# Performance work log

Hardware: AMD Instinct MI355X
Metric: run time of the kernel (lower is better)

The kernel has to match this reference:

```python
import jax, jax.numpy as jnp
from jax import lax
import numpy as np

D_MODEL = 1024
BATCH = 4
SEQ = 4096
DEPTH = 2

PLE_DIM = 256
D_FF = 2816
LN_EPS = 1e-5
RMS_EPS = 1e-6
DEEPNORM_ALPHA = (2 * DEPTH) ** 0.25
DEEPNORM_BETA = (8 * DEPTH) ** -0.25

GDN_HEADS = 8
GDN_DK = 64
GDN_DV = 64
GDN_CONV = 4
GDN_CHUNK = 64

SB_HEADS = 4
SB_DIM = 64

MLA_HEADS = 4
MLA_NOPE = 64
MLA_ROPE = 32
MLA_V = 64
MLA_Q_RANK = 256
MLA_KV_RANK = 128
ROPE_BASE = 10000.0

Q_BLOCK = 128

MIX_WIDTH = GDN_HEADS * GDN_DV + SB_HEADS * SB_DIM + MLA_HEADS * MLA_V
IN_WIDTHS = (
    GDN_HEADS * GDN_DK, GDN_HEADS * GDN_DK, GDN_HEADS * GDN_DV,
    GDN_HEADS * GDN_DV,
    GDN_HEADS, GDN_HEADS,
    SB_HEADS * SB_DIM, SB_HEADS * SB_DIM, SB_HEADS * SB_DIM,
    MLA_Q_RANK,
    MLA_KV_RANK + MLA_ROPE,
)
IN_TOTAL = int(sum(IN_WIDTHS))
IN_SPLITS = tuple(int(s) for s in np.cumsum(IN_WIDTHS)[:-1])
GDN_CONV_CH = 2 * GDN_HEADS * GDN_DK + GDN_HEADS * GDN_DV


def layer_norm(x, g, b):
    xf = x.astype(jnp.float32)
    mu = jnp.mean(xf, axis=-1, keepdims=True)
    var = jnp.mean(jnp.square(xf - mu), axis=-1, keepdims=True)
    y = (xf - mu) * lax.rsqrt(var + LN_EPS)
    return (y * g.astype(jnp.float32) + b.astype(jnp.float32)).astype(x.dtype)


def rms_norm(x, w):
    xf = x.astype(jnp.float32)
    y = xf * lax.rsqrt(jnp.mean(jnp.square(xf), axis=-1, keepdims=True) + RMS_EPS)
    return (y * w.astype(jnp.float32)).astype(x.dtype)


def l2_normalize(x):
    xf = x.astype(jnp.float32)
    return xf * lax.rsqrt(jnp.sum(jnp.square(xf), axis=-1, keepdims=True) + RMS_EPS)


def swiglu(h, w_in, w_out):
    gate, up = jnp.split(h @ w_in, 2, axis=-1)
    return (jax.nn.silu(gate) * up) @ w_out


def causal_depthwise_conv(x, w):
    k_width, ch = w.shape
    return lax.conv_general_dilated(
        x, w[:, None, :].astype(x.dtype), window_strides=(1,), padding=[(k_width - 1, 0)],
        dimension_numbers=("NWC", "WIO", "NWC"), feature_group_count=ch)


def rope_tables(positions):
    inv = 1.0 / (ROPE_BASE ** (jnp.arange(0, MLA_ROPE, 2, dtype=jnp.float32) / MLA_ROPE))
    ang = positions.astype(jnp.float32)[..., None] * inv
    return jnp.cos(ang), jnp.sin(ang)


def apply_rope(x, cos, sin):
    x1, x2 = jnp.split(x.astype(jnp.float32), 2, axis=-1)
    return jnp.concatenate([x1 * cos - x2 * sin, x2 * cos + x1 * sin], axis=-1).astype(x.dtype)


def chunk_gated_delta_rule(q, k, v, g, beta):
    B, S, H, DK = q.shape
    DV = v.shape[-1]
    C = GDN_CHUNK
    N = S // C
    f32 = jnp.float32

    def chunks(t):
        t = t.astype(f32).reshape((B, N, C) + t.shape[2:])
        return jnp.moveaxis(jnp.moveaxis(t, 3, 2), 1, 0)

    qc, kc, vc, gc, bc = (chunks(t) for t in (q, k, v, g, beta))
    gc = jnp.cumsum(gc, axis=-1)
    incl = jnp.tril(jnp.ones((C, C), dtype=bool))
    strict = jnp.tril(jnp.ones((C, C), dtype=bool), -1)
    diff = gc[..., :, None] - gc[..., None, :]
    decay = jnp.where(incl, jnp.exp(jnp.where(incl, diff, 0.0)), 0.0)
    kb = kc * bc[..., None]
    lhs = jnp.where(strict, jnp.einsum('nbhid,nbhjd->nbhij', kb, kc) * decay, 0.0) + jnp.eye(C, dtype=f32)
    u = lax.linalg.triangular_solve(lhs, vc * bc[..., None], left_side=True, lower=True, unit_diagonal=True)
    w = lax.linalg.triangular_solve(lhs, kb * jnp.exp(gc)[..., None], left_side=True, lower=True, unit_diagonal=True)
    qk = jnp.where(incl, jnp.einsum('nbhid,nbhjd->nbhij', qc, kc) * decay, 0.0)
    q_dec = qc * jnp.exp(gc)[..., None]
    k_dec = kc * jnp.exp(gc[..., -1:] - gc)[..., None]
    g_last = jnp.exp(gc[..., -1])

    def step(state, xs):
        u_n, w_n, qk_n, qd_n, kd_n, gl_n = xs
        v_new = u_n - jnp.einsum('bhck,bhkv->bhcv', w_n, state)
        o_n = jnp.einsum('bhck,bhkv->bhcv', qd_n, state) + jnp.einsum('bhij,bhjv->bhiv', qk_n, v_new)
        state = state * gl_n[..., None, None] + jnp.einsum('bhck,bhcv->bhkv', kd_n, v_new)
        return state, o_n

    s0 = jnp.zeros((B, H, DK, DV), f32)
    _, o = lax.scan(step, s0, (u, w, qk, q_dec, k_dec, g_last))
    return jnp.transpose(o, (1, 0, 3, 2, 4)).reshape(B, S, H, DV)


def gated_deltanet(gq, gk, gv, gz, ga, gb, conv_w, a_log, dt_bias, norm_w):
    B, S, _ = gq.shape
    f32 = jnp.float32
    qkv = jax.nn.silu(causal_depthwise_conv(jnp.concatenate([gq, gk, gv], axis=-1), conv_w))
    q, k, v = jnp.split(qkv, [GDN_HEADS * GDN_DK, 2 * GDN_HEADS * GDN_DK], axis=-1)
    q = l2_normalize(q.reshape(B, S, GDN_HEADS, GDN_DK)) * (GDN_DK ** -0.5)
    k = l2_normalize(k.reshape(B, S, GDN_HEADS, GDN_DK))
    v = v.reshape(B, S, GDN_HEADS, GDN_DV)
    beta = jax.nn.sigmoid(gb.astype(f32))
    g = -jnp.exp(a_log.astype(f32)) * jax.nn.softplus(ga.astype(f32) + dt_bias.astype(f32))
    o = chunk_gated_delta_rule(q, k, v, g, beta)
    o = rms_norm(o, norm_w) * jax.nn.silu(gz.reshape(B, S, GDN_HEADS, GDN_DV).astype(f32))
    return o.reshape(B, S, GDN_HEADS * GDN_DV).astype(gq.dtype)


def to_query_blocks(t):
    B, S = t.shape[:2]
    return jnp.swapaxes(t.reshape((B, S // Q_BLOCK, Q_BLOCK) + t.shape[2:]), 0, 1)


def from_query_blocks(t):
    t = jnp.swapaxes(t, 0, 1)
    return t.reshape((t.shape[0], t.shape[1] * t.shape[2]) + t.shape[3:])


def stick_breaking_attention(q, k, v):
    S = q.shape[1]
    scale = SB_DIM ** -0.5
    kpos = jnp.arange(S)

    def block(args):
        qb, i = args
        z = jnp.einsum('bqhd,bkhd->bhqk', qb, k).astype(jnp.float32) * scale
        qpos = i * Q_BLOCK + jnp.arange(Q_BLOCK)
        mask = kpos[None, :] < qpos[:, None]
        log_1m = jnp.where(mask, jax.nn.log_sigmoid(-z), 0.0)
        rest = lax.cumsum(log_1m, axis=3, reverse=True) - log_1m
        wts = jnp.where(mask, jnp.exp(jax.nn.log_sigmoid(z) + rest), 0.0)
        return jnp.einsum('bhqk,bkhd->bqhd', wts.astype(v.dtype), v)

    nb = S // Q_BLOCK
    out = lax.map(block, (to_query_blocks(q), jnp.arange(nb)))
    return from_query_blocks(out)


def mla_attention(q_nope, q_rope, k_nope, k_rope, v):
    S = q_nope.shape[1]
    scale = (MLA_NOPE + MLA_ROPE) ** -0.5
    kpos = jnp.arange(S)

    def block(args):
        qn, qr, i = args
        s = (jnp.einsum('bqhd,bkhd->bhqk', qn, k_nope) + jnp.einsum('bqhd,bkd->bhqk', qr, k_rope)).astype(jnp.float32) * scale
        qpos = i * Q_BLOCK + jnp.arange(Q_BLOCK)
        s = jnp.where(kpos[None, :] <= qpos[:, None], s, -jnp.inf)
        pr = jax.nn.softmax(s, axis=-1)
        return jnp.einsum('bhqk,bkhd->bqhd', pr.astype(v.dtype), v)

    nb = S // Q_BLOCK
    out = lax.map(block, (to_query_blocks(q_nope), to_query_blocks(q_rope), jnp.arange(nb)))
    return from_query_blocks(out)


def hybrid_mixer(h, cos, sin, w_in, conv_w, a_log, dt_bias, gdn_norm_w, q_norm_w, kv_norm_w, w_uq, w_ukv, w_o):
    B, S, _ = h.shape
    proj = h @ w_in
    gq, gk, gv, gz, ga, gb, sq, sk, sv, mq, mkv = jnp.split(proj, IN_SPLITS, axis=-1)
    o_gdn = gated_deltanet(gq, gk, gv, gz, ga, gb, conv_w, a_log, dt_bias, gdn_norm_w)
    shp = (B, S, SB_HEADS, SB_DIM)
    o_sb = stick_breaking_attention(sq.reshape(shp), sk.reshape(shp), sv.reshape(shp)).reshape(B, S, SB_HEADS * SB_DIM)
    qf = (rms_norm(mq, q_norm_w) @ w_uq).reshape(B, S, MLA_HEADS, MLA_NOPE + MLA_ROPE)
    q_nope, q_rope = jnp.split(qf, [MLA_NOPE], axis=-1)
    ckv, k_rope = jnp.split(mkv, [MLA_KV_RANK], axis=-1)
    kvf = (rms_norm(ckv, kv_norm_w) @ w_ukv).reshape(B, S, MLA_HEADS, MLA_NOPE + MLA_V)
    k_nope, v_mla = jnp.split(kvf, [MLA_NOPE], axis=-1)
    q_rope = apply_rope(q_rope, cos[:, :, None, :], sin[:, :, None, :])
    k_rope = apply_rope(k_rope, cos, sin)
    o_mla = mla_attention(q_nope, q_rope, k_nope, k_rope, v_mla).reshape(B, S, MLA_HEADS * MLA_V)
    return jnp.concatenate([o_gdn, o_sb, o_mla], axis=-1) @ w_o


def setup_inputs(seed: int = 0) -> dict:
    key = jax.random.key(seed)
    ks = jax.random.split(key, 24)
    f32 = jnp.float32
    L = DEPTH

    def nrm(k, shape, scale):
        return jax.random.normal(k, shape, f32) * scale

    x = nrm(ks[0], (BATCH, SEQ, D_MODEL), 1.0)
    p = nrm(ks[1], (DEPTH, BATCH, SEQ, PLE_DIM), 1.0)
    positions = (jnp.arange(SEQ, dtype=jnp.int32)[None, :]
                 + jax.random.randint(ks[2], (BATCH, 1), 0, 1024, dtype=jnp.int32))
    a_init = jax.random.uniform(ks[7], (L, GDN_HEADS), f32, 1.0, 16.0)
    dt = jnp.exp(jax.random.uniform(ks[8], (L, GDN_HEADS), f32, np.log(1e-3), np.log(1e-1)))
    return {
        "x": x,
        "p": p,
        "positions": positions,
        "ffa_w_in": nrm(ks[3], (L, D_MODEL, 2 * D_FF), D_MODEL ** -0.5),
        "ffa_w_out": nrm(ks[4], (L, D_FF, D_MODEL), D_FF ** -0.5 * DEEPNORM_BETA),
        "mix_w_in": nrm(ks[5], (L, D_MODEL, IN_TOTAL), D_MODEL ** -0.5),
        "gdn_conv_w": nrm(ks[6], (L, GDN_CONV, GDN_CONV_CH), GDN_CONV ** -0.5),
        "gdn_a_log": jnp.log(a_init),
        "gdn_dt_bias": dt + jnp.log(-jnp.expm1(-dt)),
        "gdn_norm_w": 1.0 + nrm(ks[9], (L, GDN_DV), 0.02),
        "mla_q_norm_w": 1.0 + nrm(ks[10], (L, MLA_Q_RANK), 0.02),
        "mla_kv_norm_w": 1.0 + nrm(ks[11], (L, MLA_KV_RANK), 0.02),
        "mla_w_uq": nrm(ks[12], (L, MLA_Q_RANK, MLA_HEADS * (MLA_NOPE + MLA_ROPE)), MLA_Q_RANK ** -0.5),
        "mla_w_ukv": nrm(ks[13], (L, MLA_KV_RANK, MLA_HEADS * (MLA_NOPE + MLA_V)), MLA_KV_RANK ** -0.5),
        "mix_w_o": nrm(ks[14], (L, MIX_WIDTH, D_MODEL), MIX_WIDTH ** -0.5 * DEEPNORM_BETA),
        "ffb_w_in": nrm(ks[15], (L, D_MODEL, 2 * D_FF), D_MODEL ** -0.5),
        "ffb_w_out": nrm(ks[16], (L, D_FF, D_MODEL), D_FF ** -0.5 * DEEPNORM_BETA),
        "ln_g": 1.0 + nrm(ks[17], (L, 3, D_MODEL), 0.02),
        "ln_b": nrm(ks[18], (L, 3, D_MODEL), 0.02),
        "ple_w_gate": nrm(ks[19], (L, D_MODEL, D_MODEL), D_MODEL ** -0.5),
        "ple_w_proj": nrm(ks[20], (L, PLE_DIM, D_MODEL), PLE_DIM ** -0.5 * DEEPNORM_BETA),
    }


def reference(x, p, positions, ffa_w_in, ffa_w_out, mix_w_in, gdn_conv_w, gdn_a_log, gdn_dt_bias,
              gdn_norm_w, mla_q_norm_w, mla_kv_norm_w, mla_w_uq, mla_w_ukv, mix_w_o,
              ffb_w_in, ffb_w_out, ln_g, ln_b, ple_w_gate, ple_w_proj):
    cos, sin = rope_tables(positions)
    h = x
# ... rest of the reference not shown
```

## Files before the change

### kernel.hip

```cpp
#include <hip/hip_runtime.h>
#include <hip/hip_cooperative_groups.h>
#include <cstdio>
#include <cstdint>
namespace cg = cooperative_groups;

#ifndef MK_ONE_LAUNCH
#define MK_ONE_LAUNCH 1
#endif

#define LAS __attribute__((address_space(3)))
#define DI __device__ __forceinline__
typedef unsigned short bf16_t;
typedef short bf16x8 __attribute__((ext_vector_type(8)));
typedef float f32x4 __attribute__((ext_vector_type(4)));
typedef float f32x2 __attribute__((ext_vector_type(2)));
typedef float f32x16 __attribute__((ext_vector_type(16)));
typedef unsigned u32x4 __attribute__((ext_vector_type(4)));
typedef unsigned u32x2 __attribute__((ext_vector_type(2)));

DI unsigned pk2(float lo, float hi) { typedef __bf16 b2 __attribute__((ext_vector_type(2))); f32x2 v = {lo, hi}; b2 b = __builtin_convertvector(v, b2); return __builtin_bit_cast(unsigned, b); }
DI float bflo(unsigned w) { return __uint_as_float(w << 16); }
DI float bfhi(unsigned w) { return __uint_as_float(w & 0xffff0000u); }
DI float bf2f(bf16_t u) { return __uint_as_float(((unsigned)u) << 16); }
DI bf16_t f2bf(float f) { return (bf16_t)(pk2(f, 0.f) & 0xffffu); }
// ... 481 lines not shown
    {
        const int g = lane >> 4, nn = lane & 15, cb = 16 * wid + nn;
#pragma unroll
        for (int blk = 0; blk < 4; ++blk) {
            f32x4 acc;
#pragma unroll
            for (int r = 0; r < 4; ++r) acc[r] = rhs[(16 * blk + 4 * g + r) * 132 + cb];
#pragma unroll
            for (int k4 = 0; k4 < 4 * blk; ++k4) { const float av = -Lm[(4 * k4 + g) * 68 + 16 * blk + nn], bv = rhs[(4 * k4 + g) * 132 + cb];
                acc = __builtin_amdgcn_mfma_f32_16x16x4f32(av, bv, acc, 0, 0, 0); }
#pragma unroll
            for (int r = 0; r < 4; ++r) rhs[(16 * blk + 4 * g + r) * 132 + cb] = acc[r];
            f32x4 xs = (f32x4){0.f, 0.f, 0.f, 0.f};
#pragma unroll
            for (int k4 = 0; k4 < 4; ++k4) { const float av = DIV[blk * 320 + nn * 20 + 4 * k4 + g], bv = rhs[(16 * blk + 4 * k4 + g) * 132 + cb];
                xs = __builtin_amdgcn_mfma_f32_16x16x4f32(av, bv, xs, 0, 0, 0); }
#pragma unroll
            for (int r = 0; r < 4; ++r) rhs[(16 * blk + 4 * g + r) * 132 + cb] = xs[r];
        }
    }
    LBAR();
    if (stop == 5) return;
    {
        const int idx = tid; const int mt = idx >> 8, ks = (idx >> 6) & 3, ln = idx & 63, i = 32 * mt + (ln & 31), hh = ln >> 5, k0 = 16 * ks + 4 * hh;
        const f32x4 a = *(const LAS f32x4*)(rhs + i * 132 + 64 + k0), bq = *(const LAS f32x4*)(rhs + i * 132 + 64 + k0 + 8);
        u32x4 w; w.x = pk2(-a[0], -a[1]); w.y = pk2(-a[2], -a[3]); w.z = pk2(-bq[0], -bq[1]); w.w = pk2(-bq[2], -bq[3]);
        *(u32x4*)(gout + idx * 16) = w;
        const int tile = idx >> 7, ln2 = (idx >> 1) & 63, half = idx & 1, ct = tile >> 1, vt = tile & 1, vcol = 32 * vt + (ln2 & 31), h2 = ln2 >> 5;
        float v[8];
#pragma unroll
        for (int e = 0; e < 8; ++e) { const int r = 8 * half + e; v[e] = rhs[(32 * ct + crow(r, h2)) * 132 + vcol]; }
        u32x4 wu; wu.x = pk2(v[0], v[1]); wu.y = pk2(v[2], v[3]); wu.z = pk2(v[4], v[5]); wu.w = pk2(v[6], v[7]);
        *(u32x4*)(gout + 4 * 8192 + idx * 16) = wu;
        if (tid == 0) GL[item] = expf(glog);
    }
}

DI int pos16(int t) { const int x = t & 15; return (t & ~15) | (8 * ((x >> 2) & 1) + 4 * (x >> 3) + (x & 3)); }
DI void mla_prep_item(const Ctx& c, int item, const bf16_t* proj, const float* qnw, const float* kvnw, const bf16_t* Wuq, const bf16_t* Wukv, const f32x2* RT,
                      bf16_t* MQ, bf16_t* MK, bf16_t* MVT, bf16_t* SVT) {
    const int tid = c.tid, lane = c.lane, wid = c.wid;
    const int tok0 = item * 64, b = item >> 6, s0 = (item & 63) * 64;
    LAS bf16_t* A1 = (LAS bf16_t*)c.lds;
    LAS bf16_t* A2 = (LAS bf16_t*)(c.lds + 33792);
    LAS bf16_t* OUT = (LAS bf16_t*)(c.lds + 51200);
    LAS bf16_t* VT = (LAS bf16_t*)(c.lds + 101376);
    LBAR();
    { const int row = 8 * wid + (lane >> 3), ch = lane & 7; const size_t ro = (size_t)(tok0 + row) * NINP;
        u32x4 xq[4], xk[2];
#pragma unroll
        for (int q = 0; q < 4; ++q) xq[q] = *(const u32x4*)(proj + ro + C_MQ + ch * 32 + q * 8);
#pragma unroll
        for (int q = 0; q < 2; ++q) xk[q] = *(const u32x4*)(proj + ro + C_CKV + ch * 16 + q * 8);
        const unsigned r1 = *(const unsigned*)(proj + ro + C_KR + 2 * ch), r2 = *(const unsigned*)(proj + ro + C_KR + 16 + 2 * ch);
        const f32x4 cs = *(const f32x4*)(RT + (size_t)(tok0 + row) * 16 + 2 * ch);
        float ss = 0.f, sk = 0.f;
#pragma unroll
        for (int q = 0; q < 4; ++q) { ss += bflo(xq[q].x) * bflo(xq[q].x) + bfhi(xq[q].x) * bfhi(xq[q].x) + bflo(xq[q].y) * bflo(xq[q].y) + bfhi(xq[q].y) * bfhi(xq[q].y)
                                          + bflo(xq[q].z) * bflo(xq[q].z) + bfhi(xq[q].z) * bfhi(xq[q].z) + bflo(xq[q].w) * bflo(xq[q].w) + bfhi(xq[q].w) * bfhi(xq[q].w); }
#pragma unroll
        for (int q = 0; q < 2; ++q) { sk += bflo(xk[q].x) * bflo(xk[q].x) + bfhi(xk[q].x) * bfhi(xk[q].x) + bflo(xk[q].y) * bflo(xk[q].y) + bfhi(xk[q].y) * bfhi(xk[q].y)
                                          + bflo(xk[q].z) * bflo(xk[q].z) + bfhi(xk[q].z) * bfhi(xk[q].z) + bflo(xk[q].w) * bflo(xk[q].w) + bfhi(xk[q].w) * bfhi(xk[q].w); }
        ss += __shfl_xor(ss, 1); sk += __shfl_xor(sk, 1); ss += __shfl_xor(ss, 2); sk += __shfl_xor(sk, 2); ss += __shfl_xor(ss, 4); sk += __shfl_xor(sk, 4);
        const float rq = __builtin_amdgcn_rsqf(ss * (1.f / 256.f) + 1e-6f), rk = __builtin_amdgcn_rsqf(sk * (1.f / 128.f) + 1e-6f);
        __builtin_amdgcn_sched_barrier(0);
#pragma unroll
        for (int q = 0; q < 4; ++q) { const f32x4 n0 = *(const f32x4*)(qnw + ch * 32 + q * 8), n1 = *(const f32x4*)(qnw + ch * 32 + q * 8 + 4); u32x4 o;
            o.x = pk2(bflo(xq[q].x) * rq * n0[0], bfhi(xq[q].x) * rq * n0[1]); o.y = pk2(bflo(xq[q].y) * rq * n0[2], bfhi(xq[q].y) * rq * n0[3]);
            o.z = pk2(bflo(xq[q].z) * rq * n1[0], bfhi(xq[q].z) * rq * n1[1]); o.w = pk2(bflo(xq[q].w) * rq * n1[2], bfhi(xq[q].w) * rq * n1[3]);
            *(LAS u32x4*)(A1 + row * 264 + ch * 32 + q * 8) = o; __builtin_amdgcn_sched_barrier(0); }
#pragma unroll
        for (int q = 0; q < 2; ++q) { const f32x4 n0 = *(const f32x4*)(kvnw + ch * 16 + q * 8), n1 = *(const f32x4*)(kvnw + ch * 16 + q * 8 + 4); u32x4 o;
            o.x = pk2(bflo(xk[q].x) * rk * n0[0], bfhi(xk[q].x) * rk * n0[1]); o.y = pk2(bflo(xk[q].y) * rk * n0[2], bfhi(xk[q].y) * rk * n0[3]);
            o.z = pk2(bflo(xk[q].z) * rk * n1[0], bfhi(xk[q].z) * rk * n1[1]); o.w = pk2(bflo(xk[q].w) * rk * n1[2], bfhi(xk[q].w) * rk * n1[3]);
            *(LAS u32x4*)(A2 + row * 136 + ch * 16 + q * 8) = o; __builtin_amdgcn_sched_barrier(0); }
        { const float x1a = bflo(r1), x1b = bfhi(r1), x2a = bflo(r2), x2b = bfhi(r2);
            const unsigned y1 = pk2(x1a * cs[0] - x2a * cs[1], x1b * cs[2] - x2b * cs[3]), y2 = pk2(x2a * cs[0] + x1a * cs[1], x2b * cs[2] + x1b * cs[3]);
#pragma unroll
            for (int hh = 0; hh < 4; ++hh) { *(unsigned*)(MK + (size_t)(tok0 + row) * 384 + hh * 96 + 64 + 2 * ch) = y1; *(unsigned*)(MK + (size_t)(tok0 + row) * 384 + hh * 96 + 80 + 2 * ch) = y2; } }
    }
#pragma unroll
    for (int q = 0; q < 4; ++q) { const int ch = tid + 512 * q, t = ch & 63, c8 = ch >> 6; const u32x4 w = *(const u32x4*)(proj + (size_t)(tok0 + t) * NINP + C_SV + c8 * 8); const int p = pos16(t);
        VT[(c8 * 8 + 0) * 72 + p] = (bf16_t)(w.x & 0xffff); VT[(c8 * 8 + 1) * 72 + p] = (bf16_t)(w.x >> 16); VT[(c8 * 8 + 2) * 72 + p] = (bf16_t)(w.y & 0xffff); VT[(c8 * 8 + 3) * 72 + p] = (bf16_t)(w.y >> 16);
        VT[(c8 * 8 + 4) * 72 + p] = (bf16_t)(w.z & 0xffff); VT[(c8 * 8 + 5) * 72 + p] = (bf16_t)(w.z >> 16); VT[(c8 * 8 + 6) * 72 + p] = (bf16_t)(w.w & 0xffff); VT[(c8 * 8 + 7) * 72 + p] = (bf16_t)(w.w >> 16); }
    LBAR();
#pragma unroll
    for (int q = 0; q < 4; ++q) { const int ch = tid + 512 * q, row = ch >> 3, cc = ch & 7; const u32x4 w = *(const LAS u32x4*)(VT + row * 72 + cc * 8);
        *(u32x4*)(SVT + ((size_t)(b * 4 + (row >> 6)) * 64 + (row & 63)) * SEQ + s0 + cc * 8) = w; }
    {
        f32x4 acc[4][3];
#pragma unroll
        for (int m = 0; m < 4; ++m)
#pragma unroll
            for (int nf = 0; nf < 3; ++nf) acc[m][nf] = (f32x4){0.f, 0.f, 0.f, 0.f};
#pragma unroll 2
        for (int kk = 0; kk < 8; ++kk) { bf16x8 a[4], bb[3];
#pragma unroll
            for (int m = 0; m < 4; ++m) a[m] = *(const LAS bf16x8*)(A1 + (16 * m + (lane & 15)) * 264 + kk * 32 + (lane >> 4) * 8);
#pragma unroll
            for (int nf = 0; nf < 3; ++nf) bb[nf] = *(const bf16x8*)(Wuq + (size_t)(16 * (3 * wid + nf) + (lane & 15)) * 256 + kk * 32 + (lane >> 4) * 8);
#pragma unroll
            for (int m = 0; m < 4; ++m)
#pragma unroll
                for (int nf = 0; nf < 3; ++nf) acc[m][nf] = MFMA16(a[m], bb[nf], acc[m][nf]); }
        const float SC = 0.10206207261596575f * 1.4426950408889634f;
#pragma unroll
        for (int m = 0; m < 4; ++m)
#pragma unroll
            for (int r = 0; r < 4; ++r) { const int t = 16 * m + 4 * (lane >> 4) + r;
                float v0 = acc[m][0][r], v1 = acc[m][1][r], v2 = acc[m][2][r];
                { const f32x2 cs = RT[(tok0 + t) * 16 + (lane & 15)]; const float y1 = v1 * cs[0] - v2 * cs[1], y2 = v2 * cs[0] + v1 * cs[1]; v1 = (wid & 1) ? y1 : v1; v2 = (wid & 1) ? y2 : v2; }
                LAS bf16_t* o = OUT + t * 392 + 48 * wid + (lane & 15);
                o[0] = f2bf(v0 * SC); o[16] = f2bf(v1 * SC); o[32] = f2bf(v2 * SC); }
    }
    LBAR();
#pragma unroll
    for (int q = 0; q < 6; ++q) { const int ch = tid + 512 * q, row = ch / 48, cc = ch % 48; const u32x4 w = *(const LAS u32x4*)(OUT + row * 392 + cc * 8);
        *(u32x4*)(MQ + (size_t)(tok0 + row) * 384 + cc * 8) = w; }
    LBAR();
    {   f32x4 acc[4][4];
#pragma unroll
        for (int m = 0; m < 4; ++m)
#pragma unroll
            for (int nf = 0; nf < 4; ++nf) acc[m][nf] = (f32x4){0.f, 0.f, 0.f, 0.f};
#pragma unroll 2
        for (int kk = 0; kk < 4; ++kk) { bf16x8 a[4], bb[4];
#pragma unroll
            for (int m = 0; m < 4; ++m) a[m] = *(const LAS bf16x8*)(A2 + (16 * m + (lane & 15)) * 136 + kk * 32 + (lane >> 4) * 8);
#pragma unroll
            for (int nf = 0; nf < 4; ++nf) bb[nf] = *(const bf16x8*)(Wukv + (size_t)(64 * wid + 16 * nf + (lane & 15)) * 128 + kk * 32 + (lane >> 4) * 8);
#pragma unroll
            for (int m = 0; m < 4; ++m)
#pragma unroll
                for (int nf = 0; nf < 4; ++nf) acc[m][nf] = MFMA16(a[m], bb[nf], acc[m][nf]); }
        const int hh = wid >> 1;
#pragma unroll
        for (int m = 0; m < 4; ++m)
#pragma unroll
            for (int r = 0; r < 4; ++r) { const int t = 16 * m + 4 * (lane >> 4) + r;
#pragma unroll
                for (int nf = 0; nf < 4; ++nf) { const bf16_t v = f2bf(acc[m][nf][r]);
                    if (wid & 1) VT[(hh * 64 + 16 * nf + (lane & 15)) * 72 + pos16(t)] = v; else OUT[t * 392 + hh * 96 + 16 * nf + (lane & 15)] = v; } }
    }
    LBAR();
#pragma unroll
    for (int q = 0; q < 4; ++q) { const int ch = tid + 512 * q, row = ch >> 5, hh = (ch >> 3) & 3, cc = ch & 7; const u32x4 w = *(const LAS u32x4*)(OUT + row * 392 + hh * 96 + cc * 8);
        *(u32x4*)(MK + (size_t)(tok0 + row) * 384 + hh * 96 + cc * 8) = w; }
#pragma unroll
    for (int q = 0; q < 4; ++q) { const int ch = tid + 512 * q, row = ch >> 3, cc = ch & 7; const u32x4 w = *(const LAS u32x4*)(VT + row * 72 + cc * 8);
        *(u32x4*)(MVT + ((size_t)(b * 4 + (row >> 6)) * 64 + (row & 63)) * SEQ + s0 + cc * 8) = w; }
}


DI void gdn_step(const Ctx& c, const int n, const int vt, const LAS unsigned char* lds0, f32x16& S0, f32x16& S1, const float gl, bf16_t* proj, const int b, const int h) {
    const int lane = c.lane, hi = lane >> 5;
    const LAS unsigned char* sl = lds0 + (n % 3) * GSLOT;
    bf16x8 sb[4]; sb[0] = pack8(S0, 0); sb[1] = pack8(S0, 1); sb[2] = pack8(S1, 0); sb[3] = pack8(S1, 1);
    f32x16 vn[2], o[2];
#pragma unroll
    for (int ct = 0; ct < 2; ++ct) { const u32x4 u0 = *(const LAS u32x4*)(sl + 4 * 8192 + ((ct * 2 + vt) * 64 + lane) * 32), u1 = *(const LAS u32x4*)(sl + 4 * 8192 + ((ct * 2 + vt) * 64 + lane) * 32 + 16);
        vn[ct][0] = bflo(u0.x); vn[ct][1] = bfhi(u0.x); vn[ct][2] = bflo(u0.y); vn[ct][3] = bfhi(u0.y); vn[ct][4] = bflo(u0.z); vn[ct][5] = bfhi(u0.z); vn[ct][6] = bflo(u0.w); vn[ct][7] = bfhi(u0.w);
        vn[ct][8] = bflo(u1.x); vn[ct][9] = bfhi(u1.x); vn[ct][10] = bflo(u1.y); vn[ct][11] = bfhi(u1.y); vn[ct][12] = bflo(u1.z); vn[ct][13] = bfhi(u1.z); vn[ct][14] = bflo(u1.w); vn[ct][15] = bfhi(u1.w);
#pragma unroll
        for (int r = 0; r < 16; ++r) o[ct][r] = 0.f; }
#define GFRAG(mat, mt, ks) (*(const LAS bf16x8*)(sl + (mat) * 8192 + (((mt) * 4 + (ks)) * 64 + lane) * 16))
#define GLOAD4(dst, mat, mt) do { _Pragma("unroll") for (int ks_ = 0; ks_ < 4; ++ks_) dst[ks_] = GFRAG(mat, mt, ks_); } while (0)
#define SCHEDB() __builtin_amdgcn_sched_barrier(0)
#define MMA4(acc, fr, bop) do { _Pragma("unroll") for (int ks_ = 0; ks_ < 4; ++ks_) acc = MFMA32(fr[ks_], bop[ks_], acc); } while (0)
#define MMA8(acc0, acc1, f0, f1, bop) do { _Pragma("unroll") for (int ks_ = 0; ks_ < 4; ++ks_) { acc0 = MFMA32(f0[ks_], bop[ks_], acc0); acc1 = MFMA32(f1[ks_], bop[ks_], acc1); } } while (0)
    bf16x8 fa[4], fb[4], fc[4], fd[4];
    GLOAD4(fa, 0, 0); GLOAD4(fb, 0, 1); GLOAD4(fc, 1, 0); GLOAD4(fd, 1, 1); SCHEDB();
    MMA8(vn[0], vn[1], fa, fb, sb); SCHEDB();
    GLOAD4(fa, 3, 0); GLOAD4(fb, 3, 1); SCHEDB();
    MMA8(o[0], o[1], fc, fd, sb); SCHEDB();
    GLOAD4(fc, 2, 0); GLOAD4(fd, 2, 1); SCHEDB();
    bf16x8 vb[4]; vb[0] = pack8(vn[0], 0); vb[1] = pack8(vn[0], 1); vb[2] = pack8(vn[1], 0); vb[3] = pack8(vn[1], 1);
#pragma unroll
    for (int r = 0; r < 16; ++r) { S0[r] *= gl; S1[r] *= gl; }
    SCHEDB();
    MMA8(S0, S1, fa, fb, vb);
    MMA8(o[0], o[1], fc, fd, vb);
#undef MMA8
#undef GLOAD4
#undef SCHEDB
#undef MMA4
#undef GFRAG
    bf16_t* op = proj + (size_t)(b * SEQ + n * 64) * NINP + h * 64 + 32 * vt + (lane & 31);
#pragma unroll
    for (int ct = 0; ct < 2; ++ct)
#pragma unroll
        for (int r = 0; r < 16; ++r) op[(size_t)(32 * ct + crow(r, hi)) * NINP] = f2bf(o[ct][r]);
}

DI void gdn_scan(const Ctx& c, int bh, const unsigned char* gbase, const float* GL, bf16_t* proj, const float* normw) {
    const int tid = c.tid, lane = c.lane, wid = c.wid, hi = lane >> 5;
    const int b = bh >> 3, h = bh & 7;
    const unsigned char* src = gbase + (size_t)bh * 64 * GSLOT;
    __syncthreads();
#pragma unroll
    for (int q = 0; q < 5; ++q) { *(LAS u32x4*)(c.lds + tid * 16 + q * 8192) = *(const u32x4*)(src + tid * 16 + q * 8192);
        *(LAS u32x4*)(c.lds + GSLOT + tid * 16 + q * 8192) = *(const u32x4*)(src + GSLOT + tid * 16 + q * 8192); }
    f32x16 S0, S1;
#pragma unroll
    for (int r = 0; r < 16; ++r) { S0[r] = 0.f; S1[r] = 0.f; }
    LAS float* glds = (LAS float*)(c.lds + 3 * GSLOT);
    if (tid < 64) glds[tid] = GL[bh * 64 + tid];
    const int lw = wid - 2; const int np = lw < 4 ? 7 : 6;
#define GDMA(chunk) do { if ((chunk) < 64) { const unsigned char* g_ = src + (size_t)(chunk) * GSLOT + (size_t)(lw * 64 + lane) * 16; LAS unsigned char* d_ = c.lds + ((chunk) % 3) * GSLOT + lw * 1024; \
        _Pragma("unroll") for (int p = 0; p < 7; ++p) if (p < np) __builtin_amdgcn_global_load_lds((const unsigned*)(g_ + p * 6144), (LAS unsigned*)(d_ + p * 6144), 16, 0, 0); } } while (0)
    if (wid >= 2) GDMA(2);
    const LAS unsigned char* sl_base = c.lds;
    for (int n = 0; n < 64; ++n) {
        if (wid >= 2) { if (n + 2 < 64 && n > 0) { if (np == 7) asm volatile("s_waitcnt vmcnt(7)" ::: "memory"); else asm volatile("s_waitcnt vmcnt(6)" ::: "memory"); } else asm volatile("s_waitcnt vmcnt(0)" ::: "memory"); }
        LBAR();
        if (wid >= 2) { if (n > 0) GDMA(n + 2); }
        else gdn_step(c, n, wid, sl_base, S0, S1, glds[n], proj, b, h);
    }
#undef GDMA
    __syncthreads();
    { const int cg8 = tid & 7; const f32x4 nw0 = *(const f32x4*)(normw + cg8 * 8), nw1 = *(const f32x4*)(normw + cg8 * 8 + 4);
#pragma unroll 1
        for (int it0 = 0; it0 < 64; it0 += 8) {
            u32x4 ovv[8], zvv[8];
#pragma unroll
            for (int k = 0; k < 8; ++k) { const int row = (it0 + k) * 64 + (tid >> 3); const bf16_t* rp = proj + (size_t)(b * SEQ + row) * NINP;
                ovv[k] = *(const u32x4*)(rp + h * 64 + cg8 * 8); zvv[k] = *(const u32x4*)(rp + C_GZ + h * 64 + cg8 * 8); }
            __builtin_amdgcn_sched_barrier(0);
#pragma unroll
            for (int k = 0; k < 8; ++k) { const int row = (it0 + k) * 64 + (tid >> 3); bf16_t* rp = proj + (size_t)(b * SEQ + row) * NINP; const u32x4 ov = ovv[k], zv = zvv[k];
                float o[8] = {bflo(ov.x), bfhi(ov.x), bflo(ov.y), bfhi(ov.y), bflo(ov.z), bfhi(ov.z), bflo(ov.w), bfhi(ov.w)};
                const float z[8] = {bflo(zv.x), bfhi(zv.x), bflo(zv.y), bfhi(zv.y), bflo(zv.z), bfhi(zv.z), bflo(zv.w), bfhi(zv.w)};
                float ss = 0.f;
#pragma unroll
                for (int e = 0; e < 8; ++e) ss += o[e] * o[e];
                ss += __shfl_xor(ss, 1); ss += __shfl_xor(ss, 2); ss += __shfl_xor(ss, 4);
                const float rs = __builtin_amdgcn_rsqf(ss * (1.f / 64.f) + 1e-6f);
#pragma unroll
                for (int e = 0; e < 8; ++e) o[e] = o[e] * rs * (e < 4 ? nw0[e & 3] : nw1[e & 3]) * silu_f(z[e]);
                u32x4 w; w.x = pk2(o[0], o[1]); w.y = pk2(o[2], o[3]); w.z = pk2(o[4], o[5]); w.w = pk2(o[6], o[7]);
                *(u32x4*)(rp + h * 64 + cg8 * 8) = w; }
        }
    }
}

template <int MODE>
DI void attn_unit(const Ctx& c, int bh, int qb, const bf16_t* Qp, int qpitch, const bf16_t* Kp, int kpitch, const bf16_t* VTp, bf16_t* Op, int opitch) {
    constexpr int DQK = MODE ? 96 : 64, NKS = DQK / 16, KSTR = (DQK + 8) * 2, CPR = DQK / 8, KBYTES = 64 * KSTR;
    const int tid = c.tid, lane = c.lane, wid = c.wid, l31 = lane & 31, hi = lane >> 5;
    const int b = bh >> 2, hh = bh & 3; const size_t rowbase = (size_t)b * SEQ;
    const int q0 = qb * 256, qw0 = q0 + 32 * wid, NT = 4 * qb + 4;
    LAS unsigned char* KB = c.lds; LAS unsigned char* VB = c.lds + 2 * KBYTES; LAS bf16_t* OST = (LAS bf16_t*)(c.lds + 2 * KBYTES + 2 * 9216 + wid * 4608);
    const bf16_t* Kh = Kp + rowbase * kpitch + hh * DQK; const bf16_t* Vh = VTp + (size_t)(b * 4 + hh) * 64 * SEQ;
    bf16x8 qf[NKS];
#pragma unroll
    for (int ks = 0; ks < NKS; ++ks) qf[ks] = *(const bf16x8*)(Qp + (rowbase + qw0 + l31) * qpitch + hh * DQK + 16 * ks + 8 * hi);
    f32x16 o[2];
#pragma unroll
    for (int r = 0; r < 16; ++r) { o[0][r] = 0.f; o[1][r] = 0.f; }
    float mrun = -1e30f, lrun = 0.f, R = 0.f;
    bf16x8 uf[2];
    if (MODE == 0) {
#pragma unroll
        for (int s = 0; s < 2; ++s)
#pragma unroll
            for (int j = 0; j < 8; ++j) { const int k = 16 * s + 8 * (j >> 2) + 4 * hi + (j & 3); uf[s][j] = (k >= l31) ? (short)0x3F80 : (short)0; } }
    u32x4 pk_[2], pv_;
    const int krow0 = tid / CPR, kcc0 = tid % CPR, krow1 = ((tid & 255) + 512) / CPR, kcc1 = ((tid & 255) + 512) % CPR;
#define PREFETCH(t) do { const size_t kr_ = (size_t)64 * (t); pk_[0] = *(const u32x4*)(Kh + (kr_ + krow0) * kpitch + kcc0 * 8); \
        if (MODE == 1) pk_[1] = *(const u32x4*)(Kh + (kr_ + krow1) * kpitch + kcc1 * 8); \
        pv_ = *(const u32x4*)(Vh + (size_t)(tid >> 3) * SEQ + kr_ + (tid & 7) * 8); } while (0)
    int done = 0;
    PREFETCH(MODE ? 0 : NT - 1);
    for (int it = 0; it < NT; ++it) {
        const int t = MODE ? it : NT - 1 - it;
        LAS unsigned char* kb = KB + (it & 1) * KBYTES; LAS unsigned char* vbuf = VB + (it & 1) * 9216;
        *(LAS u32x4*)(kb + krow0 * KSTR + kcc0 * 16) = pk_[0];
        if (MODE == 1 && tid < 256) *(LAS u32x4*)(kb + krow1 * KSTR + kcc1 * 16) = pk_[1];
        *(LAS u32x4*)(vbuf + (tid >> 3) * 144 + (tid & 7) * 16) = pv_;
        if (MODE == 0) { if (__syncthreads_and(done)) break; } else __syncthreads();
        if (it + 1 < NT) PREFETCH(MODE ? it + 1 : NT - 2 - it);
#define KFRAG(sub, ks) (*(const LAS bf16x8*)(kb + (32 * (sub) + l31) * KSTR + (16 * (ks) + 8 * hi) * 2))
#define VFRAG(dt, sub, s2) (*(const LAS bf16x8*)(vbuf + (32 * (dt) + l31) * 144 + (32 * (sub) + 16 * (s2) + 8 * hi) * 2))
        if (MODE == 1) {
            if (64 * t <= qw0 + 31) {
                f32x16 s0, s1;
#pragma unroll
                for (int r = 0; r < 16; ++r) { s0[r] = 0.f; s1[r] = 0.f; }
                bf16x8 kf0[NKS], kf1[NKS], vf[8];
#pragma unroll
                for (int ks = 0; ks < NKS; ++ks) { kf0[ks] = KFRAG(0, ks); kf1[ks] = KFRAG(1, ks); }
                __builtin_amdgcn_sched_barrier(0);
#pragma unroll
                for (int ks = 0; ks < NKS; ++ks) { s0 = MFMA32(kf0[ks], qf[ks], s0); s1 = MFMA32(kf1[ks], qf[ks], s1); }
                __builtin_amdgcn_sched_barrier(0);
#pragma unroll
                for (int dt = 0; dt < 2; ++dt) { vf[dt * 4 + 0] = VFRAG(dt, 0, 0); vf[dt * 4 + 1] = VFRAG(dt, 0, 1); vf[dt * 4 + 2] = VFRAG(dt, 1, 0); vf[dt * 4 + 3] = VFRAG(dt, 1, 1); }
                __builtin_amdgcn_sched_barrier(0);
                if (64 * t + 63 > qw0) { const int q = qw0 + l31;
#pragma unroll
                    for (int r = 0; r < 16; ++r) { const int key = 64 * t + crow(r, hi); if (key > q) s0[r] = -INFINITY; if (key + 32 > q) s1[r] = -INFINITY; } }
                float mx = fmaxf(s0[0], s1[0]);
#pragma unroll
                for (int r = 1; r < 16; ++r) mx = fmaxf(mx, fmaxf(s0[r], s1[r]));
                mx = half_max(mx);
                const float mn = fmaxf(mrun, mx), al = fexp2(mrun - mn); mrun = mn;
                float ls = 0.f;
#pragma unroll
                for (int r = 0; r < 16; ++r) { s0[r] = fexp2(s0[r] - mn); s1[r] = fexp2(s1[r] - mn); ls += s0[r] + s1[r]; }
                lrun = lrun * al + ls;
#pragma unroll
                for (int r = 0; r < 16; ++r) { o[0][r] *= al; o[1][r] *= al; }
                const bf16x8 p0 = pack8(s0, 0), p1 = pack8(s0, 1), p2 = pack8(s1, 0), p3 = pack8(s1, 1);
#pragma unroll
                for (int dt = 0; dt < 1; ++dt) { o[0] = MFMA32(vf[0], p0, o[0]); o[1] = MFMA32(vf[4], p0, o[1]); o[0] = MFMA32(vf[1], p1, o[0]); o[1] = MFMA32(vf[5], p1, o[1]);
                    o[0] = MFMA32(vf[2], p2, o[0]); o[1] = MFMA32(vf[6], p2, o[1]); o[0] = MFMA32(vf[3], p3, o[0]); o[1] = MFMA32(vf[7], p3, o[1]); }
            }
        } else {
            const float C2 = 0.125f * 1.4426950408889634f;
#pragma unroll
            for (int sub = 1; sub >= 0; --sub) {
                const int kbase = 64 * t + 32 * sub;
                if (kbase < qw0 + 31) {
                    f32x16 s;
#pragma unroll
                    for (int r = 0; r < 16; ++r) s[r] = 0.f;
                    bf16x8 kfs[NKS], vfs[4];
#pragma unroll
                    for (int ks = 0; ks < NKS; ++ks) kfs[ks] = KFRAG(sub, ks);
                    __builtin_amdgcn_sched_barrier(0);
#pragma unroll
                    for (int ks = 0; ks < NKS; ++ks) s = MFMA32(kfs[ks], qf[ks], s);
                    __builtin_amdgcn_sched_barrier(0);
                    vfs[0] = VFRAG(0, sub, 0); vfs[1] = VFRAG(0, sub, 1); vfs[2] = VFRAG(1, sub, 0); vfs[3] = VFRAG(1, sub, 1);
                    __builtin_amdgcn_sched_barrier(0);
                    const bool need_mask = (kbase + 31 >= qw0); const int q = qw0 + l31;
                    f32x16 lm, rin; float rsum = 0.f;
#pragma unroll
                    for (int r = 0; r < 16; ++r) { const float z2 = s[r] * C2; const float e = fexp2(-fabsf(z2)); float v = -(fmaxf(z2, 0.f) + flog2(1.f + e));
                        const bool valid = !need_mask || (kbase + crow(r, hi) < q);
                        v = valid ? v : 0.f; lm[r] = v; s[r] = valid ? z2 : -INFINITY; rsum += v; rin[r] = R; }
                    f32x16 lo;
                    const bf16x8 h0 = pack8(lm, 0), h1 = pack8(lm, 1);
#pragma unroll
                    for (int r = 0; r < 8; ++r) { lo[r] = lm[r] - __uint_as_float(((unsigned)(unsigned short)h0[r]) << 16); lo[8 + r] = lm[8 + r] - __uint_as_float(((unsigned)(unsigned short)h1[r]) << 16); }
                    const bf16x8 l0 = pack8(lo, 0), l1 = pack8(lo, 1);
                    f32x16 cum = MFMA32(uf[0], h0, rin); cum = MFMA32(uf[1], h1, cum); cum = MFMA32(uf[0], l0, cum); cum = MFMA32(uf[1], l1, cum);
                    rsum = half_sum(rsum); R += rsum;
#pragma unroll
                    for (int r = 0; r < 16; ++r) s[r] = fexp2(s[r] + cum[r]);
                    const bf16x8 p0 = pack8(s, 0), p1 = pack8(s, 1);
#pragma unroll
                    for (int dt = 0; dt < 1; ++dt) { o[0] = MFMA32(vfs[0], p0, o[0]); o[1] = MFMA32(vfs[2], p0, o[1]); o[0] = MFMA32(vfs[1], p1, o[0]); o[1] = MFMA32(vfs[3], p1, o[1]); }
                }
            }
            done = __all(R < -152.0f) ? 1 : 0;
        }
#undef KFRAG
#undef VFRAG
    }
#undef PREFETCH
    float inv = 1.f;
    if (MODE == 1) { lrun = half_sum(lrun); inv = 1.f / lrun; }
#pragma unroll
    for (int dt = 0; dt < 2; ++dt)
#pragma unroll
        for (int r = 0; r < 16; ++r) OST[l31 * 72 + 32 * dt + crow(r, hi)] = f2bf(o[dt][r] * inv);
    asm volatile("s_waitcnt lgkmcnt(0)" ::: "memory");
#pragma unroll
    for (int i = 0; i < 4; ++i) { const int row = i * 8 + (lane >> 3), ch = lane & 7; const u32x4 v = *(const LAS u32x4*)(OST + row * 72 + ch * 8);
        *(u32x4*)(Op + (rowbase + qw0 + row) * opitch + hh * 64 + ch * 8) = v; }
    __syncthreads();
}


#define XB_TMO      128
#define XB_XCNT(j)  (256  + 64 * (j))
#define XB_XSUB(j)  (1280 + 64 * (j))
#define XB_XGEN(j)  (2304 + 64 * (j))
#define XB_TOP      3328
#define XB_TOPGEN   3392
#define XB_SPIN_CAP (1u << 22)
DI unsigned xb_ld(unsigned* p)              { return __hip_atomic_load(p, __ATOMIC_RELAXED, __HIP_MEMORY_SCOPE_AGENT); }
DI unsigned xb_add(unsigned* p, unsigned v) { return __hip_atomic_fetch_add(p, v, __ATOMIC_RELAXED, __HIP_MEMORY_SCOPE_AGENT); }
DI unsigned xb_xcc_id() { return (unsigned)__builtin_amdgcn_s_getreg((3 << 11) | 20) & 0xFu; }
#define XB_SPIN(cond, bar) do { unsigned _sp = 0; while (cond) { __builtin_amdgcn_s_sleep(1); \
    if ((++_sp & 255u) == 0u) { if (xb_ld(&(bar)[XB_TMO])) break; if (_sp > XB_SPIN_CAP) { atomicAdd(&(bar)[XB_TMO], 1u); break; } } } } while (0)
struct XcdBarrier { unsigned* bar; unsigned x; volatile LAS unsigned* st; };
DI XcdBarrier xcd_barrier_post(unsigned* bar, volatile LAS unsigned* st, bool post) {
    XcdBarrier b; b.bar = bar; b.x = xb_xcc_id(); b.st = st;
    if (post && threadIdx.x == 0) (void)xb_add(&bar[XB_XCNT(b.x)], 1u);
    return b;
}
DI void xcd_barrier_complete(unsigned* bar, unsigned x, unsigned& nloc, unsigned& nx) {
    const unsigned G = gridDim.x * gridDim.y * gridDim.z;
    unsigned sum, cnt, mine, sp = 0u;
// ... 167 lines not shown
```

Baseline: 2.203 ms.

## Fuse GDN output RMSNorm gating into scan via LDS handoff to helper waves

The GDN scan waves now write each chunk's output tile to a double-buffered LDS area instead of global memory. Two dedicated helper waves (wid 6,7) apply RMSNorm, the norm weight and the SiLU(z) gate one chunk behind, then store the final result. This removes the global write and reread of the GDN output and the separate post-scan normalization pass. The DMA wave set shrinks from six to four waves, each issuing ten loads per chunk, so load issue is concentrated on fewer waves and could become the bottleneck.

```diff
diff --git a/kernel.hip b/kernel.hip
--- a/kernel.hip
+++ b/kernel.hip
@@ -657,6 +657,7 @@
 }
 
 
+constexpr int OT_OFF = 3 * GSLOT + 512;
 DI void gdn_step(const Ctx& c, const int n, const int vt, const LAS unsigned char* lds0, f32x16& S0, f32x16& S1, const float gl, bf16_t* proj, const int b, const int h) {
     const int lane = c.lane, hi = lane >> 5;
     const LAS unsigned char* sl = lds0 + (n % 3) * GSLOT;
@@ -690,11 +691,11 @@
 #undef SCHEDB
 #undef MMA4
 #undef GFRAG
-    bf16_t* op = proj + (size_t)(b * SEQ + n * 64) * NINP + h * 64 + 32 * vt + (lane & 31);
+    LAS bf16_t* ot = (LAS bf16_t*)(lds0 + OT_OFF + (n & 1) * 9216) + crow(0, hi) * 72 + 32 * vt + (lane & 31);
 #pragma unroll
     for (int ct = 0; ct < 2; ++ct)
 #pragma unroll
-        for (int r = 0; r < 16; ++r) op[(size_t)(32 * ct + crow(r, hi)) * NINP] = f2bf(o[ct][r]);
+        for (int r = 0; r < 16; ++r) ot[(32 * ct + (r & 3) + 8 * (r >> 2)) * 72] = f2bf(o[ct][r]);
 }
 
 DI void gdn_scan(const Ctx& c, int bh, const unsigned char* gbase, const float* GL, bf16_t* proj, const float* normw) {
@@ -710,42 +711,48 @@
     for (int r = 0; r < 16; ++r) { S0[r] = 0.f; S1[r] = 0.f; }
     LAS float* glds = (LAS float*)(c.lds + 3 * GSLOT);
     if (tid < 64) glds[tid] = GL[bh * 64 + tid];
-    const int lw = wid - 2; const int np = lw < 4 ? 7 : 6;
+    LAS float* nwl = glds + 64; if (tid < 64) nwl[tid] = normw[tid];
+    const int lw = wid - 2;
 #define GDMA(chunk) do { if ((chunk) < 64) { const unsigned char* g_ = src + (size_t)(chunk) * GSLOT + (size_t)(lw * 64 + lane) * 16; LAS unsigned char* d_ = c.lds + ((chunk) % 3) * GSLOT + lw * 1024; \
-        _Pragma("unroll") for (int p = 0; p < 7; ++p) if (p < np) __builtin_amdgcn_global_load_lds((const unsigned*)(g_ + p * 6144), (LAS unsigned*)(d_ + p * 6144), 16, 0, 0); } } while (0)
-    if (wid >= 2) GDMA(2);
-    const LAS unsigned char* sl_base = c.lds;
-    for (int n = 0; n < 64; ++n) {
-        if (wid >= 2) { if (n + 2 < 64 && n > 0) { if (np == 7) asm volatile("s_waitcnt vmcnt(7)" ::: "memory"); else asm volatile("s_waitcnt vmcnt(6)" ::: "memory"); } else asm volatile("s_waitcnt vmcnt(0)" ::: "memory"); }
+        _Pragma("unroll") for (int p = 0; p < 10; ++p) __builtin_amdgcn_global_load_lds((const unsigned*)(g_ + p * 4096), (LAS unsigned*)(d_ + p * 4096), 16, 0, 0); } } while (0)
+#define GHELP(chunk, ZR) do { const LAS unsigned char* tp_ = c.lds + OT_OFF + ((chunk) & 1) * 9216 + lane * 144; u32x4 ov_[8]; \
+        _Pragma("unroll") for (int k = 0; k < 8; ++k) ov_[k] = *(const LAS u32x4*)(tp_ + k * 16); \
+        float ss_ = 0.f; \
+        _Pragma("unroll") for (int k = 0; k < 8; ++k) { ss_ += bflo(ov_[k].x) * bflo(ov_[k].x) + bfhi(ov_[k].x) * bfhi(ov_[k].x) + bflo(ov_[k].y) * bflo(ov_[k].y) + bfhi(ov_[k].y) * bfhi(ov_[k].y) \
+            + bflo(ov_[k].z) * bflo(ov_[k].z) + bfhi(ov_[k].z) * bfhi(ov_[k].z) + bflo(ov_[k].w) * bflo(ov_[k].w) + bfhi(ov_[k].w) * bfhi(ov_[k].w); } \
+        const float rs_ = __builtin_amdgcn_rsqf(ss_ * (1.f / 64.f) + 1e-6f); \
+        bf16_t* op_ = proj + (size_t)(b * SEQ + (chunk) * 64 + lane) * NINP + h * 64 + 32 * hc; \
+        _Pragma("unroll") for (int k = 0; k < 4; ++k) { const f32x4 n0_ = *(const LAS f32x4*)(nwl + 32 * hc + 8 * k) * rs_, n1_ = *(const LAS f32x4*)(nwl + 32 * hc + 8 * k + 4) * rs_; const u32x4 zv_ = ZR[k]; \
+            const u32x4 oq_ = hc ? ov_[4 + k] : ov_[k]; u32x4 w_; \
+            w_.x = pk2(bflo(oq_.x) * n0_[0] * silu_f(bflo(zv_.x)), bfhi(oq_.x) * n0_[1] * silu_f(bfhi(zv_.x))); w_.y = pk2(bflo(oq_.y) * n0_[2] * silu_f(bflo(zv_.y)), bfhi(oq_.y) * n0_[3] * silu_f(bfhi(zv_.y))); \
+            w_.z = pk2(bflo(oq_.z) * n1_[0] * silu_f(bflo(zv_.z)), bfhi(oq_.z) * n1_[1] * silu_f(bfhi(zv_.z))); w_.w = pk2(bflo(oq_.w) * n1_[2] * silu_f(bflo(zv_.w)), bfhi(oq_.w) * n1_[3] * silu_f(bfhi(zv_.w))); \
+            *(u32x4*)(op_ + 8 * k) = w_; } } while (0)
+#define GZLOAD(ZR, chunk) do { const bf16_t* zp_ = proj + (size_t)(b * SEQ + (chunk) * 64 + lane) * NINP + C_GZ + h * 64 + 32 * hc; \
+        _Pragma("unroll") for (int k = 0; k < 4; ++k) ZR[k] = *(const u32x4*)(zp_ + 8 * k); } while (0)
+    if (wid >= 6) {
+        const int hc = wid - 6;
+        u32x4 zA[4], zB[4];
+        GZLOAD(zA, 0);
+        for (int n = 0; n < 64; n += 2) {
+            LBAR(); if (n > 0) GHELP(n - 1, zB); GZLOAD(zB, n + 1);
+            LBAR(); GHELP(n, zA); { const int nx = n + 2 < 64 ? n + 2 : 63; GZLOAD(zA, nx); }
+        }
         LBAR();
-        if (wid >= 2) { if (n > 0) GDMA(n + 2); }
-        else gdn_step(c, n, wid, sl_base, S0, S1, glds[n], proj, b, h);
+        GHELP(63, zB);
+    } else {
+        if (wid >= 2) GDMA(2);
+        const LAS unsigned char* sl_base = c.lds;
+        for (int n = 0; n < 64; ++n) {
+            if (wid >= 2) { if (n + 2 < 64 && n > 0) asm volatile("s_waitcnt vmcnt(10)" ::: "memory"); else asm volatile("s_waitcnt vmcnt(0)" ::: "memory"); }
+            LBAR();
+            if (wid >= 2) { if (n > 0) GDMA(n + 2); }
+            else gdn_step(c, n, wid, sl_base, S0, S1, glds[n], proj, b, h);
+        }
+        LBAR();
     }
 #undef GDMA
-    __syncthreads();
-    { const int cg8 = tid & 7; const f32x4 nw0 = *(const f32x4*)(normw + cg8 * 8), nw1 = *(const f32x4*)(normw + cg8 * 8 + 4);
-#pragma unroll 1
-        for (int it0 = 0; it0 < 64; it0 += 8) {
-            u32x4 ovv[8], zvv[8];
-#pragma unroll
-            for (int k = 0; k < 8; ++k) { const int row = (it0 + k) * 64 + (tid >> 3); const bf16_t* rp = proj + (size_t)(b * SEQ + row) * NINP;
-                ovv[k] = *(const u32x4*)(rp + h * 64 + cg8 * 8); zvv[k] = *(const u32x4*)(rp + C_GZ + h * 64 + cg8 * 8); }
-            __builtin_amdgcn_sched_barrier(0);
-#pragma unroll
-            for (int k = 0; k < 8; ++k) { const int row = (it0 + k) * 64 + (tid >> 3); bf16_t* rp = proj + (size_t)(b * SEQ + row) * NINP; const u32x4 ov = ovv[k], zv = zvv[k];
-                float o[8] = {bflo(ov.x), bfhi(ov.x), bflo(ov.y), bfhi(ov.y), bflo(ov.z), bfhi(ov.z), bflo(ov.w), bfhi(ov.w)};
-                const float z[8] = {bflo(zv.x), bfhi(zv.x), bflo(zv.y), bfhi(zv.y), bflo(zv.z), bfhi(zv.z), bflo(zv.w), bfhi(zv.w)};
-                float ss = 0.f;
-#pragma unroll
-                for (int e = 0; e < 8; ++e) ss += o[e] * o[e];
-                ss += __shfl_xor(ss, 1); ss += __shfl_xor(ss, 2); ss += __shfl_xor(ss, 4);
-                const float rs = __builtin_amdgcn_rsqf(ss * (1.f / 64.f) + 1e-6f);
-#pragma unroll
-                for (int e = 0; e < 8; ++e) o[e] = o[e] * rs * (e < 4 ? nw0[e & 3] : nw1[e & 3]) * silu_f(z[e]);
-                u32x4 w; w.x = pk2(o[0], o[1]); w.y = pk2(o[2], o[3]); w.z = pk2(o[4], o[5]); w.w = pk2(o[6], o[7]);
-                *(u32x4*)(rp + h * 64 + cg8 * 8) = w; }
-        }
-    }
+#undef GHELP
+#undef GZLOAD
 }
 
 template <int MODE>
```

Result: no change. 2.171 ms (-1.4%).
